# Optimization experiments

Hardware: AMD Instinct MI355X
Metric: run time of the kernel (lower is better)

The kernel has to match this reference:

```python
"""Two-layer hybrid decoder trunk with parallel head groups (Hymba-style).

Each layer is one mixer sub-layer. The normalised residual stream is adaLN-modulated by a
per-sequence conditioning vector c. A single combined input projection feeds two parallel
head groups:
  * group A: RWKV-7 time mixing (8 heads x 64) with data-dependent vector decay and a
    generalised delta-rule state update;
  * group B: forgetting attention, FoX (8 heads x 64): causal softmax attention with a
    cumulative log-forget-gate bias, evaluated over 128-query blocks.
The projection also produces a SiLU gate path of the full mixing width (Mamba-style). Branch
outputs are concatenated over head groups, multiplied by the SiLU gate, and passed through a
single output projection. The residual update is DeepNorm post-LN:
  x <- LN(alpha * x + (1 + gate_c) * sublayer(x)).

Inputs:
  x : (BATCH, SEQ, D_MODEL) float32
  c : (BATCH, D_MODEL) float32
  per-layer parameters stacked on a leading DEPTH axis.
Output:
  (BATCH, SEQ, D_MODEL)
"""
import jax, jax.numpy as jnp
from jax import lax

D_MODEL = 1024
BATCH = 2
SEQ = 16384
DEPTH = 2

HEAD_DIM = 64
RWKV_WIDTH = D_MODEL // 2
FOX_WIDTH = D_MODEL - RWKV_WIDTH
MIX_WIDTH = RWKV_WIDTH + FOX_WIDTH
RWKV_HEADS = RWKV_WIDTH // HEAD_DIM
FOX_HEADS = FOX_WIDTH // HEAD_DIM
DECAY_LORA = 64
ICLR_LORA = 64
Q_BLOCK = 128
LN_EPS = 1e-5
GN_EPS = 64e-5
DEEPNORM_ALPHA = (2 * DEPTH) ** 0.25
DEEPNORM_BETA = (8 * DEPTH) ** -0.25

RW_R0 = 0
RW_K0 = RW_R0 + RWKV_WIDTH
RW_V0 = RW_K0 + RWKV_WIDTH
RW_WD0 = RW_V0 + RWKV_WIDTH
RW_AD0 = RW_WD0 + DECAY_LORA
RW_END = RW_AD0 + ICLR_LORA
FX_Q0 = RW_END
FX_K0 = FX_Q0 + FOX_WIDTH
FX_V0 = FX_K0 + FOX_WIDTH
FX_F0 = FX_V0 + FOX_WIDTH
FX_END = FX_F0 + FOX_HEADS
GATE0 = FX_END
P_TOTAL = GATE0 + MIX_WIDTH


def _layer_norm(x, g, b, eps=LN_EPS):
    x32 = x.astype(jnp.float32)
    mu = jnp.mean(x32, axis=-1, keepdims=True)
    var = jnp.mean(jnp.square(x32 - mu), axis=-1, keepdims=True)
    return ((x32 - mu) * lax.rsqrt(var + eps)).astype(x.dtype) * g + b


def _rwkv7_scan(r, decay, k, v, kk, kka):
    """RWKV-7 recurrence. All inputs (B, T, H, N) float32.
    S_t = S_{t-1} diag(w_t) - (S_{t-1} kk_t)(kk_t*a_t)^T + v_t k_t^T ;  y_t = S_t r_t
    S: (B, H, N_v, N_k)."""
    B, T, H, N = r.shape

    def step(S, inp):
        r_t, w_t, k_t, v_t, kk_t, b_t = inp
        sa = jnp.einsum('bhvk,bhk->bhv', S, kk_t)
        S = (S * w_t[:, :, None, :]
             - sa[..., None] * b_t[:, :, None, :]
             + v_t[..., None] * k_t[:, :, None, :])
        y = jnp.einsum('bhvk,bhk->bhv', S, r_t)
        return S, y

    S0 = jnp.zeros((B, H, N, N), jnp.float32)
    xs = (jnp.moveaxis(r, 1, 0), jnp.moveaxis(decay, 1, 0), jnp.moveaxis(k, 1, 0),
          jnp.moveaxis(v, 1, 0), jnp.moveaxis(kk, 1, 0), jnp.moveaxis(kka, 1, 0))
    _, ys = lax.scan(step, S0, xs)
    return jnp.moveaxis(ys, 0, 1)


def _fox_attention(q, k, v, log_f):
    """Forgetting attention. q,k,v: (B, T, H, D); log_f: (B, T, H) float32.
    logit[t,s] = q_t.k_s/sqrt(D) + sum_{s<j<=t} log f_j, causal; swept in Q_BLOCK query blocks."""
    B, T, H, D = q.shape
    qh = q.transpose(0, 2, 1, 3)
    kh = k.transpose(0, 2, 1, 3)
    vh = v.transpose(0, 2, 1, 3)
    cum = jnp.cumsum(log_f, axis=1).transpose(0, 2, 1)
    key_pos = jnp.arange(T)
    scale = D ** -0.5

    def block(i):
        start = i * Q_BLOCK
        qb = lax.dynamic_slice_in_dim(qh, start, Q_BLOCK, axis=2)
        cb = lax.dynamic_slice_in_dim(cum, start, Q_BLOCK, axis=2)
        s = (jnp.einsum('bhqd,bhkd->bhqk', qb, kh).astype(jnp.float32) * scale
             + cb[..., None] - cum[:, :, None, :])
        q_pos = start + jnp.arange(Q_BLOCK)
        s = jnp.where(q_pos[:, None] >= key_pos[None, :], s, -jnp.inf)
        p = jax.nn.softmax(s, axis=-1)
        return jnp.einsum('bhqk,bhkd->bhqd', p.astype(vh.dtype), vh)

    out = lax.map(block, jnp.arange(T // Q_BLOCK))
    return out.transpose(1, 0, 3, 2, 4).reshape(B, T, H * D)


def _hybrid_layer(x, c, w_ada, b_ada, w_in, rwkv_mix, w0, w_up, a0, a_up, k_k, k_a, r_k,
                  gn_g, gn_b, fox_bf, w_out, ln_g, ln_b):
    B, T, _ = x.shape
    mod = c @ w_ada + b_ada
    shift, scale, gate = jnp.split(mod, 3, axis=-1)
    h = x * (1.0 + scale[:, None, :]) + shift[:, None, :]

    proj = h @ w_in

    rw = proj[..., :RW_END]
    rw_prev = jnp.pad(rw, ((0, 0), (1, 0), (0, 0)))[:, :-1]
    rw = rw + (rw_prev - rw) * rwkv_mix
    hs = (B, T, RWKV_HEADS, HEAD_DIM)
    r = rw[..., RW_R0:RW_K0].astype(jnp.float32)
    k = rw[..., RW_K0:RW_V0].astype(jnp.float32)
    v = rw[..., RW_V0:RW_WD0].astype(jnp.float32)
    w_low = rw[..., RW_WD0:RW_AD0].astype(jnp.float32)
    a_low = rw[..., RW_AD0:RW_END].astype(jnp.float32)
    w_log = -jax.nn.softplus(-(w0 + jnp.tanh(w_low) @ w_up)) - 0.5
    decay = jnp.exp(-jnp.exp(w_log))
    a = jax.nn.sigmoid(a0 + a_low @ a_up)
    kk = (k * k_k).reshape(hs)
    kk = kk / jnp.maximum(jnp.sqrt(jnp.sum(kk * kk, axis=-1, keepdims=True)), 1e-12)
    k = k * (1.0 + (a - 1.0) * k_a)
    r_h, k_h, v_h, a_h = r.reshape(hs), k.reshape(hs), v.reshape(hs), a.reshape(hs)
    y_a = _rwkv7_scan(r_h, decay.reshape(hs), k_h, v_h, kk, kk * a_h)
    mu = jnp.mean(y_a, axis=-1, keepdims=True)
    var = jnp.mean(jnp.square(y_a - mu), axis=-1, keepdims=True)
    y_a = ((y_a - mu) * lax.rsqrt(var + GN_EPS)).reshape(B, T, RWKV_WIDTH) * gn_g + gn_b
    bonus = jnp.sum(r_h * k_h * r_k.reshape(RWKV_HEADS, HEAD_DIM), axis=-1, keepdims=True) * v_h
    y_a = (y_a + bonus.reshape(B, T, RWKV_WIDTH)).astype(x.dtype)

    fs = (B, T, FOX_HEADS, HEAD_DIM)
    q_f = proj[..., FX_Q0:FX_K0].reshape(fs)
    k_f = proj[..., FX_K0:FX_V0].reshape(fs)
    v_f = proj[..., FX_V0:FX_F0].reshape(fs)
    log_f = jax.nn.log_sigmoid(proj[..., FX_F0:FX_END].astype(jnp.float32) + fox_bf)
    y_b = _fox_attention(q_f, k_f, v_f, log_f).astype(x.dtype)

    g_path = jax.nn.silu(proj[..., GATE0:P_TOTAL])
    y = jnp.concatenate([y_a, y_b], axis=-1) * g_path
    out = y @ w_out

    return _layer_norm(DEEPNORM_ALPHA * x + (1.0 + gate[:, None, :]) * out, ln_g, ln_b)


def setup_inputs(seed: int = 0) -> dict:
    key = jax.random.key(seed)
    ks = jax.random.split(key, 24)
    f32 = jnp.float32
    nrm = lambda k, shape, s: (jax.random.normal(k, shape, f32) * s)

    x = jax.random.normal(ks[0], (BATCH, SEQ, D_MODEL), f32)
    c = jax.random.normal(ks[1], (BATCH, D_MODEL), f32)
    emb_ln_g = 1.0 + nrm(ks[2], (D_MODEL,), 0.02)
    emb_ln_b = nrm(ks[3], (D_MODEL,), 0.02)

    w_ada = nrm(ks[4], (DEPTH, D_MODEL, 3 * D_MODEL), 0.1 * D_MODEL ** -0.5)
    b_ada = nrm(ks[5], (DEPTH, 3 * D_MODEL), 0.01)
    col_scale = (jnp.ones((P_TOTAL,), f32)
                 .at[RW_V0:RW_WD0].set(DEEPNORM_BETA)
                 .at[FX_V0:FX_F0].set(DEEPNORM_BETA))
    w_in = nrm(ks[6], (DEPTH, D_MODEL, P_TOTAL), D_MODEL ** -0.5) * col_scale
    rwkv_mix = jax.random.uniform(ks[7], (DEPTH, RW_END), f32)
    w0 = jax.random.uniform(ks[8], (DEPTH, RWKV_WIDTH), f32, -6.0, -1.0)
    w_up = nrm(ks[9], (DEPTH, DECAY_LORA, RWKV_WIDTH), 0.1 * DECAY_LORA ** -0.5)
    a0 = nrm(ks[10], (DEPTH, RWKV_WIDTH), 0.1)
    a_up = nrm(ks[11], (DEPTH, ICLR_LORA, RWKV_WIDTH), 0.1 * ICLR_LORA ** -0.5)
    k_k = 0.85 + nrm(ks[12], (DEPTH, RWKV_WIDTH), 0.02)
    k_a = 1.0 + nrm(ks[13], (DEPTH, RWKV_WIDTH), 0.02)
    r_k = nrm(ks[14], (DEPTH, RWKV_WIDTH), 0.1)
    gn_g = 1.0 + nrm(ks[15], (DEPTH, RWKV_WIDTH), 0.02)
    gn_b = nrm(ks[16], (DEPTH, RWKV_WIDTH), 0.02)
    fox_bf = 3.0 + nrm(ks[17], (DEPTH, FOX_HEADS), 0.5)
    w_out = nrm(ks[18], (DEPTH, MIX_WIDTH, D_MODEL), MIX_WIDTH ** -0.5) * DEEPNORM_BETA
    ln_g = 1.0 + nrm(ks[19], (DEPTH, D_MODEL), 0.02)
    ln_b = nrm(ks[20], (DEPTH, D_MODEL), 0.02)
    return {"x": x, "c": c, "emb_ln_g": emb_ln_g, "emb_ln_b": emb_ln_b,
            "w_ada": w_ada, "b_ada": b_ada, "w_in": w_in, "rwkv_mix": rwkv_mix,
            "w0": w0, "w_up": w_up, "a0": a0, "a_up": a_up, "k_k": k_k, "k_a": k_a,
            "r_k": r_k, "gn_g": gn_g, "gn_b": gn_b, "fox_bf": fox_bf, "w_out": w_out,
            "ln_g": ln_g, "ln_b": ln_b}


def reference(x, c, emb_ln_g, emb_ln_b, w_ada, b_ada, w_in, rwkv_mix, w0, w_up, a0, a_up,
              k_k, k_a, r_k, gn_g, gn_b, fox_bf, w_out, ln_g, ln_b):
    h = _layer_norm(x, emb_ln_g, emb_ln_b)
    for l in range(DEPTH):
        h = _hybrid_layer(h, c, w_ada[l], b_ada[l], w_in[l], rwkv_mix[l], w0[l], w_up[l],
                          a0[l], a_up[l], k_k[l], k_a[l], r_k[l], gn_g[l], gn_b[l],
                          fox_bf[l], w_out[l], ln_g[l], ln_b[l])
    return h
```

## Files before the change

### kernel.hip

```cpp
#include <hip/hip_runtime.h>
#include <cstdio>
#include <cstdint>
namespace pg8 {
#define PG8_LAS __attribute__((address_space(3)))
typedef unsigned short bf16_t;
typedef short bf16x8 __attribute__((ext_vector_type(8)));
typedef float f32x4 __attribute__((ext_vector_type(4)));
typedef unsigned u32x4 __attribute__((ext_vector_type(4)));
constexpr int BM = 256, BK = 64, HALF = 128, HTB = HALF * BK * 2  , STAGE_BYTES = 8 * HTB, NXCD = 8, WGM = 8;

__host__ __device__ __forceinline__ int lds_byte(int r, int c) { const int st = (r >> 4) * 2 + (c >> 5), rr = r & 15, cc = c & 31, ob = rr * 64 + cc * 2; return st * 1024 + (ob ^ (((ob >> 9) & 1) << 5)); }
__host__ __device__ __forceinline__ void stage_rc(int b, int& R, int& C) { const int st = b / 1024, sb = b % 1024, swz = sb ^ (((sb >> 9) & 1) << 5); R = (st >> 1) * 16 + swz / 64; C = (st & 1) * 32 + (swz % 64) / 2; }
__host__ __device__ __forceinline__ int perm32(int rho) { const int n = rho >> 4, i = rho & 15; return 8 * (i >> 2) + 4 * n + (i & 3); }

struct Unit { int pm, pn; };
struct Gemm { const bf16_t* A; const bf16_t* Bt; int M, N, K; };

struct StaticOrder {
    int nM, nN, nwg, G, c;
    __host__ __device__ void init(int M, int N, int G_, int c_) { nM = M / BM; nN = N / BM; nwg = nM * nN; G = G_; c = c_; }
    __host__ __device__ bool next(int i, Unit& u) const {
        const long L = (long)i * G + c; if (L >= nwg) return false;
        int wgid = (int)L; { const int q = nwg / NXCD, r = nwg % NXCD, xcd = wgid % NXCD, off = wgid / NXCD; wgid = (xcd < r ? xcd * (q + 1) : r * (q + 1) + (xcd - r) * q) + off; }
        const int nig = WGM * nN, gid = wgid / nig, fm = gid * WGM, gsz = (nM - fm) < WGM ? (nM - fm) : WGM;
// ... 134 lines not shown
        if constexpr (!Epi::AFTER_DRAIN) { E(acc, cur, wr, wc, fr, fq); S.done(cur); }
        if (!has_next) break;
#pragma unroll
        for (int a = 0; a < 2; ++a)
#pragma unroll
            for (int b = 0; b < 2; ++b)
#pragma unroll
                for (int m = 0; m < 4; ++m)
#pragma unroll
                    for (int n = 0; n < 2; ++n) acc[a][b][m][n] = (f32x4){0.f, 0.f, 0.f, 0.f};
        cur = nxt; cA = nA; cB = nB; ++ui;
        if constexpr (ALIGN_EPI) { if (wr == 1) PG8_BAR; }
    }
    PG8_WAIT_V(0);
    if constexpr (!ALIGN_EPI) { if (wr == 0) PG8_BAR; }
    PG8_BAR;
    if constexpr (Epi::AFTER_DRAIN) { E.fused(acc, cur, wr, wc, fr, fq, lds, wid, lane); S.done(cur); }
#undef PG8_SA
#undef PG8_SB
#undef PG8_STAGE
#undef PG8_LDA
#undef PG8_LDB
#undef PG8_MMA
#undef PG8_WAIT_V
#undef PG8_WAIT_L
#undef PG8_BAR
#undef PG8_SCHED
}
}
#include <hip/hip_cooperative_groups.h>
namespace cg = cooperative_groups;
#define LAS __attribute__((address_space(3)))
typedef unsigned short bf16;
typedef float f32x4 __attribute__((ext_vector_type(4)));
typedef float f32x2 __attribute__((ext_vector_type(2)));
typedef float f32x16 __attribute__((ext_vector_type(16)));
typedef short bf16x8 __attribute__((ext_vector_type(8)));
typedef short s16x4 __attribute__((ext_vector_type(4)));
typedef unsigned u32x4 __attribute__((ext_vector_type(4)));
typedef unsigned u32x2 __attribute__((ext_vector_type(2)));
typedef __bf16 bf16x2_t __attribute__((ext_vector_type(2)));

constexpr int BATCH = 2, T = 16384, D = 1024, M = BATCH * T, DEPTH = 2;
constexpr int NPROJ = 4352, NSRC = 4232;
constexpr int LDA = 1280, LDV = 512, LDB = 2560;
constexpr float LN_EPS = 1e-5f, GN_EPS = 64e-5f;
constexpr float DN_ALPHA = 1.41421356237f;
constexpr float C2 = 0.125f * 1.4426950408889634f;
constexpr float L2E = 1.4426950408889634f;
constexpr size_t MiB = 1u << 20;
constexpr size_t WS_CTL = 0, CTL_ZERO_BYTES = 1 * MiB;
constexpr size_t WS_WIN = 2 * MiB, WS_WOUT = 20 * MiB, WS_CUM = 24 * MiB, WS_SCS = 25 * MiB, WS_SCN = 30 * MiB;
constexpr size_t WS_XN = WS_SCN, WS_YM = WS_SCN;
constexpr size_t WS_LORA = 29 * MiB;
constexpr size_t WS_PA = 190 * MiB, WS_YA = WS_PA, WS_PV = 270 * MiB, WS_PB = 302 * MiB, WS_VS = 462 * MiB, WS_FS = 494 * MiB, WS_SI = 502 * MiB, WS_END = 506 * MiB;
constexpr int CW_QUEUE = 64;
constexpr int CW_KMAX = 1024;
constexpr int CW_MOD = 16384;
constexpr int LDS_BYTES = 147456;
#ifndef PROBE_REP
#define PROBE_REP 0
#endif

__device__ __forceinline__ unsigned f2bf(float f) { unsigned u = __builtin_bit_cast(unsigned, f); return (u + 0x7fffu + ((u >> 16) & 1u)) >> 16; }
__device__ __forceinline__ unsigned pk2(float lo, float hi) { return f2bf(lo) | (f2bf(hi) << 16); }
__device__ __forceinline__ float bf2f(unsigned short v) { return __uint_as_float(((unsigned)v) << 16); }
__device__ __forceinline__ float bflo(unsigned w) { return __uint_as_float(w << 16); }
__device__ __forceinline__ float bfhi(unsigned w) { return __uint_as_float(w & 0xffff0000u); }
__device__ __forceinline__ unsigned cvtpk(float lo, float hi) { f32x2 v = {lo, hi}; bf16x2_t b = __builtin_convertvector(v, bf16x2_t); return __builtin_bit_cast(unsigned, b); }
__device__ __forceinline__ float row16_sum(float x) {
    x += __uint_as_float(__builtin_amdgcn_update_dpp(0, __float_as_uint(x), 0xB1, 0xF, 0xF, true));
    x += __uint_as_float(__builtin_amdgcn_update_dpp(0, __float_as_uint(x), 0x4E, 0xF, 0xF, true));
    x += __uint_as_float(__builtin_amdgcn_update_dpp(0, __float_as_uint(x), 0x141, 0xF, 0xF, true));
    x += __uint_as_float(__builtin_amdgcn_update_dpp(0, __float_as_uint(x), 0x140, 0xF, 0xF, true));
    return x;
}
__device__ __forceinline__ float wave_sum(float v) { v = row16_sum(v); v += __shfl_xor(v, 16); v += __shfl_xor(v, 32); return v; }
__device__ __forceinline__ float fast_sigmoid(float x) { return 1.f / (1.f + __expf(-x)); }

struct Args { const float* in[21]; float* out; unsigned char* ws; };

struct EpiProj {
    static constexpr bool PERM = true, AFTER_DRAIN = false;
    bf16 *PA, *PVb, *PB;
    __device__ __forceinline__ void operator()(const pg8::f32x4 (&acc)[2][2][4][2], const pg8::Unit& u, int wr, int wc, int fr, int fq) const {
        const int row0 = u.pm * 256 + wr * 64 + fr; const int pn = u.pn;
        bf16* base; int ldc, colt; float sc = 1.f; bool act = false;
        if (pn < 4) { base = PA; ldc = LDA; colt = pn * 256; }
        else if (pn < 6) { base = PVb; ldc = LDV; colt = (pn - 4) * 256; }
        else if (pn == 6) { base = PA; ldc = LDA; colt = 1024; }
        else { base = PB; ldc = LDB; colt = (pn - 7) * 256; if (pn < 9) sc = C2; if (pn >= 13) act = true; }
        const int col0 = colt + wc * 32 + 8 * fq;
#pragma unroll
        for (int ai = 0; ai < 2; ++ai)
#pragma unroll
            for (int m = 0; m < 4; ++m) { bf16* rowp = base + (size_t)(row0 + ai * 128 + m * 16) * ldc + col0;
#pragma unroll
                for (int bj = 0; bj < 2; ++bj) { pg8::f32x4 v0 = acc[ai][bj][m][0], v1 = acc[ai][bj][m][1];
                    if (act) {
#pragma unroll
                        for (int e = 0; e < 4; ++e) { v0[e] = v0[e] * fast_sigmoid(v0[e]); v1[e] = v1[e] * fast_sigmoid(v1[e]); } }
                    v0 = v0 * sc; v1 = v1 * sc; u32x4 w; w.x = cvtpk(v0[0], v0[1]); w.y = cvtpk(v0[2], v0[3]); w.z = cvtpk(v1[0], v1[1]); w.w = cvtpk(v1[2], v1[3]);
                    *(u32x4*)(rowp + bj * 128) = w; } }
    }
};
struct EpiOut {
// ... 83 lines not shown
        for (int u = 0; u < 2; ++u) { const int m = m0 + u;
            const float rstd = 1.f / sqrtf(s2[u] * (1.f / D) + LN_EPS);
            f32x4* o = (f32x4*)(dst + (size_t)m * D) + lane;
            const int b = m >= T ? 1 : 0;
#pragma unroll
            for (int j = 0; j < 4; ++j) { const f32x4 hv = v[u][j] * rstd * gv[j] + bv[j]; o[64 * j] = hv;
                if (modn) { const f32x4 sh = ((const f32x4*)(modn + b * 3072))[lane + 64 * j], sc = ((const f32x4*)(modn + b * 3072 + 1024))[lane + 64 * j];
                    const f32x4 y = hv * (sc + 1.0f) + sh; u32x2 w; w.x = pk2(y.x, y.y); w.y = pk2(y.z, y.w);
                    *((u32x2*)(xn + (size_t)m * D) + lane + 64 * j) = w; } } }
    }
}
__device__ __forceinline__ int crow(int r, int hi) { return (r & 3) + 8 * (r >> 2) + 4 * hi; }
__device__ __forceinline__ float tanh_fast(float x) { const float e = __expf(2.f * x); return 1.f - 2.f / (e + 1.f); }
__device__ __forceinline__ void cum_kmax(const Args& a, LAS unsigned char* lds, int l, int bh, int tid, int lane, int wave) {
    const int b = bh >> 3, h = bh & 7;
    const bf16* PA = (const bf16*)(a.ws + WS_PA); const bf16* PB = (const bf16*)(a.ws + WS_PB);
    float* cum = (float*)(a.ws + WS_CUM) + (size_t)bh * T;
    const float bf = a.in[17][l * 8 + h];
    LAS float* red = (LAS float*)lds;
    const int t0 = tid * 32;
    float s = 0.f, kmx = 0.f;
#pragma unroll 1
    for (int i = 0; i < 32; ++i) { const size_t m = (size_t)b * T + t0 + i;
        const float z = bf2f(PA[m * LDA + 1152 + h]) + bf;
        const float lf = fminf(z, 0.f) - log1pf(__expf(-fabsf(z)));
        s += lf; cum[t0 + i] = s;
        const u32x4* kr = (const u32x4*)(PB + m * LDB + 512 + h * 64); float q = 0.f;
#pragma unroll
        for (int c = 0; c < 8; ++c) { const u32x4 w = kr[c];
            q += bflo(w.x) * bflo(w.x) + bfhi(w.x) * bfhi(w.x) + bflo(w.y) * bflo(w.y) + bfhi(w.y) * bfhi(w.y) + bflo(w.z) * bflo(w.z) + bfhi(w.z) * bfhi(w.z) + bflo(w.w) * bflo(w.w) + bfhi(w.w) * bfhi(w.w); }
        kmx = fmaxf(kmx, q); }
    red[tid] = s;
#pragma unroll
    for (int o = 1; o < 64; o <<= 1) kmx = fmaxf(kmx, __shfl_xor(kmx, o));
    if (lane == 0) red[512 + wave] = kmx;
    __syncthreads();
    if (tid == 0) { float run = 0.f; for (int i = 0; i < 512; ++i) { const float v = red[i]; red[i] = run; run += v; }
        float k = 0.f; for (int i = 0; i < 8; ++i) k = fmaxf(k, red[512 + i]);
        ((float*)(a.ws + WS_CTL))[CW_KMAX + 16 * l + bh] = sqrtf(k); }
    __syncthreads();
    const float off = red[tid];
#pragma unroll 1
    for (int i = 0; i < 32; ++i) cum[t0 + i] += off;
    __syncthreads();
}
__device__ __forceinline__ void prep_phase(const Args& a, LAS unsigned char* lds, int l, int tid, int lane, int wave, int G) {
    const bf16* PA = (const bf16*)(a.ws + WS_PA); const bf16* PV = (const bf16*)(a.ws + WS_PV);
    bf16* SCN = (bf16*)(a.ws + WS_SCN); float* SCS = (float*)(a.ws + WS_SCS); bf16* VS = (bf16*)(a.ws + WS_VS);
    LAS unsigned char* lowL = lds;
    LAS bf16* CL = (LAS bf16*)(lds + 16384);
    const int c = tid, h = wave, r32 = lane & 31, hi = lane >> 5;
    const bf16* LT = (const bf16*)(a.ws + WS_LORA) + (size_t)l * 2 * 512 * 64;
    const float* mix = a.in[7] + l * 1664;
    const float mix_r = mix[c], mix_k = mix[512 + c], mix_v = mix[1024 + c];
    const int ftok = tid >> 3, fi0 = (tid & 7) * 16;
    f32x4 mlow[4];
#pragma unroll
    for (int q = 0; q < 4; ++q) mlow[q] = *(const f32x4*)(mix + 1536 + fi0 + 4 * q);
    const float w0c = a.in[8][l * 512 + c], a0c = a.in[10][l * 512 + c], kkc = a.in[12][l * 512 + c], kac = a.in[13][l * 512 + c], rkc = a.in[14][l * 512 + c];
    unsigned* pq = (unsigned*)(a.ws + WS_CTL) + CW_QUEUE + 1024 + 64 * l;
    volatile LAS unsigned* ptask = (volatile LAS unsigned*)(lds + 140000);
    for (;;) {
        __syncthreads();
        if (tid == 0) ptask[0] = atomicAdd(pq, 1u);
        __syncthreads();
        const unsigned ptk = ptask[0];
        if (ptk >= 16u + (unsigned)(M / 64)) break;
        if (ptk < 16u) { cum_kmax(a, lds + 135168, l, (int)ptk, tid, lane, wave); continue; }
        const int chunk = (int)ptk - 16;
        const int m0 = chunk * 64, b = m0 >= T ? 1 : 0, t0 = m0 - b * T; const int bh = b * 8 + h;
        { const int m = m0 + ftok, t = t0 + ftok;
          const u32x4* cp = (const u32x4*)(PA + (size_t)m * LDA + 1024 + fi0);
          const u32x4 c0 = cp[0], c1 = cp[1]; u32x4 p0 = {0u, 0u, 0u, 0u}, p1 = p0;
          if (t > 0) { const u32x4* pp = (const u32x4*)(PA + (size_t)(m - 1) * LDA + 1024 + fi0); p0 = pp[0]; p1 = pp[1]; }
          float cur[16], prv[16];
          cur[0] = bflo(c0.x); cur[1] = bfhi(c0.x); cur[2] = bflo(c0.y); cur[3] = bfhi(c0.y); cur[4] = bflo(c0.z); cur[5] = bfhi(c0.z); cur[6] = bflo(c0.w); cur[7] = bfhi(c0.w);
          cur[8] = bflo(c1.x); cur[9] = bfhi(c1.x); cur[10] = bflo(c1.y); cur[11] = bfhi(c1.y); cur[12] = bflo(c1.z); cur[13] = bfhi(c1.z); cur[14] = bflo(c1.w); cur[15] = bfhi(c1.w);
          prv[0] = bflo(p0.x); prv[1] = bfhi(p0.x); prv[2] = bflo(p0.y); prv[3] = bfhi(p0.y); prv[4] = bflo(p0.z); prv[5] = bfhi(p0.z); prv[6] = bflo(p0.w); prv[7] = bfhi(p0.w);
          prv[8] = bflo(p1.x); prv[9] = bfhi(p1.x); prv[10] = bflo(p1.y); prv[11] = bfhi(p1.y); prv[12] = bflo(p1.z); prv[13] = bfhi(p1.z); prv[14] = bflo(p1.w); prv[15] = bfhi(p1.w);
#pragma unroll
          for (int q = 0; q < 16; ++q) { float val = cur[q] + (prv[q] - cur[q]) * mlow[q >> 2][q & 3]; if (fi0 < 64) val = tanh_fast(val); cur[q] = val; }
          u32x4 o0 = {cvtpk(cur[0], cur[1]), cvtpk(cur[2], cur[3]), cvtpk(cur[4], cur[5]), cvtpk(cur[6], cur[7])};
          u32x4 o1 = {cvtpk(cur[8], cur[9]), cvtpk(cur[10], cur[11]), cvtpk(cur[12], cur[13]), cvtpk(cur[14], cur[15])};
          const int ch = 2 * (tid & 7);
          *(LAS u32x4*)(lowL + ftok * 256 + ((ch ^ (ftok & 7)) << 4)) = o0; *(LAS u32x4*)(lowL + ftok * 256 + (((ch + 1) ^ (ftok & 7)) << 4)) = o1; }
        __syncthreads();
        float pr = 0.f, pk = 0.f, pv = 0.f;
        if (t0 > 0) { pr = bf2f(PA[(size_t)(m0 - 1) * LDA + c]); pk = bf2f(PA[(size_t)(m0 - 1) * LDA + 512 + c]); pv = bf2f(PV[(size_t)(m0 - 1) * LDV + c]); }
#pragma unroll 1
        for (int tr = 0; tr < 2; ++tr) {
            { f32x16 Cw0 = {}, Cw1 = {}, Ca0 = {}, Ca1 = {};
              const int trow = 32 * tr + r32;
              bf16x8 Bw[2][4], Ba[2][4];
#pragma unroll
              for (int tc = 0; tc < 2; ++tc)
#pragma unroll
                for (int sx = 0; sx < 4; ++sx) { const int n = 64 * h + 32 * tc + r32;
                    Bw[tc][sx] = __builtin_bit_cast(bf16x8, *(const u32x4*)(LT + (size_t)n * 64 + 16 * sx + 8 * hi));
                    Ba[tc][sx] = __builtin_bit_cast(bf16x8, *(const u32x4*)(LT + 512 * 64 + (size_t)n * 64 + 16 * sx + 8 * hi)); }
#pragma unroll
              for (int sx = 0; sx < 4; ++sx) {
                  const bf16x8 Aw = *(const LAS bf16x8*)(lowL + trow * 256 + (((2 * sx + hi) ^ (trow & 7)) << 4));
                  const bf16x8 Aa = *(const LAS bf16x8*)(lowL + trow * 256 + (((8 + 2 * sx + hi) ^ (trow & 7)) << 4));
                  Cw0 = __builtin_amdgcn_mfma_f32_32x32x16_bf16(Aw, Bw[0][sx], Cw0, 0, 0, 0); Cw1 = __builtin_amdgcn_mfma_f32_32x32x16_bf16(Aw, Bw[1][sx], Cw1, 0, 0, 0);
                  Ca0 = __builtin_amdgcn_mfma_f32_32x32x16_bf16(Aa, Ba[0][sx], Ca0, 0, 0, 0); Ca1 = __builtin_amdgcn_mfma_f32_32x32x16_bf16(Aa, Ba[1][sx], Ca1, 0, 0, 0); }
#pragma unroll
              for (int r = 0; r < 16; ++r) { LAS bf16* row = CL + crow(r, hi) * 1024 + 64 * h + r32;
                  row[0] = (bf16)f2bf(Cw0[r]); row[32] = (bf16)f2bf(Cw1[r]); row[512] = (bf16)f2bf(Ca0[r]); row[544] = (bf16)f2bf(Ca1[r]); } }
            __syncthreads();
#pragma unroll 1
            for (int g = 0; g < 4; ++g) {
                const int tl0 = g * 8, mg = m0 + 32 * tr + tl0, tg = t0 + 32 * tr + tl0;
                float cr[8], ck[8], cv[8];
#pragma unroll
                for (int tt = 0; tt < 8; ++tt) { cr[tt] = bf2f(PA[(size_t)(mg + tt) * LDA + c]); ck[tt] = bf2f(PA[(size_t)(mg + tt) * LDA + 512 + c]); cv[tt] = bf2f(PV[(size_t)(mg + tt) * LDV + c]); }
                float rr[8], kkr[8], kp[8], vv[8], av[8], omw[8], red[32];
#pragma unroll
                for (int tt = 0; tt < 8; ++tt) {
                    const float prr = tt ? cr[tt - 1] : pr, prk = tt ? ck[tt - 1] : pk, prv = tt ? cv[tt - 1] : pv;
                    const float r = cr[tt] + (prr - cr[tt]) * mix_r, k = ck[tt] + (prk - ck[tt]) * mix_k; vv[tt] = cv[tt] + (prv - cv[tt]) * mix_v;
                    const float wl = w0c + bf2f(CL[(tl0 + tt) * 1024 + c]), al = a0c + bf2f(CL[(tl0 + tt) * 1024 + 512 + c]);
                    const float z = -wl; const float sp = fmaxf(z, 0.f) + __logf(1.f + __expf(-fabsf(z)));
                    const float e = __expf(-sp - 0.5f); omw[tt] = 1.f - __expf(-e);
                    av[tt] = fast_sigmoid(al);
                    kkr[tt] = k * kkc; kp[tt] = k * (1.f + (av[tt] - 1.f) * kac); rr[tt] = r;
                    red[tt] = kkr[tt] * kkr[tt]; red[8 + tt] = kkr[tt] * av[tt] * r; red[16 + tt] = kp[tt] * r; red[24 + tt] = r * kp[tt] * rkc;
                }
                pr = cr[7]; pk = ck[7]; pv = cv[7];
#pragma unroll
                for (int i = 0; i < 32; ++i) red[i] = row16_sum(red[i]);
#pragma unroll
                for (int o = 16; o < 64; o <<= 1) {
#pragma unroll
                    for (int i = 0; i < 32; ++i) red[i] += __shfl_xor(red[i], o); }
#pragma unroll
                for (int tt = 0; tt < 8; ++tt) {
                    const float inv = 1.f / fmaxf(sqrtf(red[tt]), 1e-12f);
                    const float kk = kkr[tt] * inv, bbv = kk * av[tt], wr = (1.f - omw[tt]) * rr[tt];
                    bf16* rec = SCN + ((size_t)bh * T + tg + tt) * 320 + lane;
                    rec[0] = (bf16)f2bf(kk); rec[64] = (bf16)f2bf(wr); rec[128] = (bf16)f2bf(omw[tt]); rec[192] = (bf16)f2bf(bbv); rec[256] = (bf16)f2bf(kp[tt]);
                    VS[(size_t)(mg + tt) * 512 + c] = (bf16)f2bf(vv[tt]);
                    if (lane == 0) { f32x4 sc = {red[8 + tt] * inv, red[16 + tt], red[24 + tt], 0.f}; *(f32x4*)(SCS + ((size_t)bh * T + tg + tt) * 4) = sc; }
                }
            }
            __syncthreads();
        }
    }
    __syncthreads();
}

__device__ __forceinline__ float dppf(float x, const int ctrl_sel) {
    unsigned u = __float_as_uint(x), r;
    if (ctrl_sel == 0) r = __builtin_amdgcn_update_dpp(0, u, 0xB1, 0xF, 0xF, true);
    else if (ctrl_sel == 1) r = __builtin_amdgcn_update_dpp(0, u, 0x4E, 0xF, 0xF, true);
    else r = __builtin_amdgcn_update_dpp(0, u, 0x141, 0xF, 0xF, true);
    return __uint_as_float(r);
}
__device__ __forceinline__ float red8(float x) { x += dppf(x, 0); x += dppf(x, 1); x += dppf(x, 2); return x; }
constexpr int SC_CH = 32, SC_STEP = 1024, SC_BUF = SC_CH * SC_STEP, SC_VOFF = 2 * SC_BUF, SC_SOFF = SC_VOFF + 2 * SC_CH * 64 * 4, SC_ROWB = SC_SOFF + 2 * SC_CH * 16;
constexpr int NSEG = 16, SEGLEN = T / NSEG;
typedef float f32x4m __attribute__((ext_vector_type(4)));
template <bool PASSC> __device__ __forceinline__ void scan_task(const Args& a, LAS unsigned char* lds, int bh, int seg, int tid, int lane, int wave, unsigned* cntp) {
    const int b = bh >> 3, h = bh & 7;
    const int t0 = seg * SEGLEN;
    const bf16* SCN = (const bf16*)(a.ws + WS_SCN) + ((size_t)bh * T + t0) * 320;
    const float* SCS = (const float*)(a.ws + WS_SCS) + ((size_t)bh * T + t0) * 4;
    const bf16* VS = (const bf16*)(a.ws + WS_VS) + ((size_t)b * T + t0) * 512 + h * 64;
    float* YA = (float*)(a.ws + WS_YA) + ((size_t)b * T + t0) * 512 + h * 64;
    float* FSb = (float*)(a.ws + WS_FS) + (size_t)bh * NSEG * 128 * 64;
    constexpr int NCH = SEGLEN / SC_CH;
    const int n16 = lane & 15, g = lane >> 4;
    const bool ident = !PASSC && wave >= 4;
    const bool active = PASSC ? (wave < 4) : true;
    const int row = 16 * (wave & 3) + n16;
    f32x4 Sf[4];
#pragma unroll
    for (int i = 0; i < 4; ++i) Sf[i] = (f32x4){0.f, 0.f, 0.f, 0.f};
    __syncthreads();
    if constexpr (PASSC) {
        if (active && seg > 0) { const float* SIp = (const float*)(a.ws + WS_SI) + ((size_t)(bh * NSEG + seg) * 64 + row) * 64 + 4 * g;
#pragma unroll
            for (int t4 = 0; t4 < 4; ++t4) Sf[t4] = *(const f32x4*)(SIp + 16 * t4); }
    } else if (ident) {
#pragma unroll
        for (int i = 0; i < 4; ++i)
#pragma unroll
            for (int e = 0; e < 4; ++e) Sf[i][e] = (16 * i + 4 * g + e == row) ? 1.f : 0.f;
    }
    u32x4 mreg[2], breg, kreg; u32x4 vreg = {0u, 0u, 0u, 0u}; f32x4 sreg;
    auto gload = [&](int c) {
        const u32x4* src = (const u32x4*)(SCN + (size_t)c * SC_CH * 320);
        { const int st = tid / 24, q = tid - st * 24; mreg[0] = src[st * 40 + q]; }
        if (tid < 256) { const int jj = 512 + tid, st = jj / 24, q = jj - st * 24; mreg[1] = src[st * 40 + q];
            const int s2 = tid >> 3, e8 = tid & 7; breg = src[s2 * 40 + 24 + e8]; kreg = src[s2 * 40 + 32 + e8]; }
        if (tid < 256) vreg = *(const u32x4*)(VS + (size_t)(c * SC_CH + (tid >> 3)) * 512 + (tid & 7) * 8);
        else if (tid < 288) sreg = *(const f32x4*)(SCS + (size_t)(c * SC_CH + (tid - 256)) * 4);
    };
    auto lwrite = [&](int c) {
        LAS unsigned char* bp = lds + (c & 1) * SC_BUF;
// ... 73 lines not shown
    }
    if constexpr (PASSC) yflush(NCH - 1);
    if constexpr (!PASSC) { float* fp = FSb + ((size_t)seg * 128 + (ident ? 64 : 0) + row) * 64 + 4 * g;
#pragma unroll
        for (int t4 = 0; t4 < 4; ++t4) *(f32x4*)(fp + 16 * t4) = Sf[t4];
        volatile LAS unsigned* lastf = (volatile LAS unsigned*)(lds + 140064);
        __threadfence();
        __syncthreads();
        if (tid == 0) lastf[0] = atomicAdd(cntp, 1u);
        __syncthreads();
        if (lastf[0] == (unsigned)(NSEG - 2)) {
            __threadfence();
            LAS float* rowb = (LAS float*)(lds + SC_ROWB);
            LAS float* pbuf = (LAS float*)lds;
            float* SIb = (float*)(a.ws + WS_SI) + (size_t)bh * NSEG * 64 * 64;
            const int crow_ = tid >> 3, kq = (tid & 7) * 8;
            f32x4 c0 = {0.f, 0.f, 0.f, 0.f}, c1 = c0, pr0, pr1;
            { const float* Pk = FSb + ((size_t)0 * 128 + 64 + crow_) * 64 + kq; pr0 = __builtin_nontemporal_load((const f32x4*)Pk); pr1 = __builtin_nontemporal_load((const f32x4*)(Pk + 4)); }
            for (int k = 0; k < NSEG - 1; ++k) {
                const float* Uk = FSb + ((size_t)k * 128 + crow_) * 64 + kq;
                f32x4 a0 = __builtin_nontemporal_load((const f32x4*)Uk), a1 = __builtin_nontemporal_load((const f32x4*)(Uk + 4));
                *(LAS f32x4*)(rowb + crow_ * 64 + kq) = c0; *(LAS f32x4*)(rowb + crow_ * 64 + kq + 4) = c1;
                *(LAS f32x4*)(pbuf + crow_ * 64 + kq) = pr0; *(LAS f32x4*)(pbuf + crow_ * 64 + kq + 4) = pr1;
                __syncthreads();
                if (k + 2 < NSEG) { const float* Pn = FSb + ((size_t)(k + 1) * 128 + 64 + crow_) * 64 + kq; pr0 = __builtin_nontemporal_load((const f32x4*)Pn); pr1 = __builtin_nontemporal_load((const f32x4*)(Pn + 4)); }
                if (k > 0) {
#pragma unroll 4
                    for (int jj = 0; jj < 64; ++jj) { const float sj = rowb[crow_ * 64 + jj]; a0 += *(const LAS f32x4*)(pbuf + jj * 64 + kq) * sj; a1 += *(const LAS f32x4*)(pbuf + jj * 64 + kq + 4) * sj; } }
                c0 = a0; c1 = a1;
                float* sp_ = SIb + ((size_t)(k + 1) * 64 + crow_) * 64 + kq; *(f32x4*)sp_ = c0; *(f32x4*)(sp_ + 4) = c1;
                __syncthreads();
            }
        }
    }
}

typedef short v4i16_t __attribute__((ext_vector_type(4)));
__device__ __forceinline__ s16x4 vtr(const LAS unsigned char* p) { return __builtin_bit_cast(s16x4, __builtin_amdgcn_ds_read_tr16_b64_v4i16((LAS v4i16_t*)p)); }
constexpr int AT_KS = 0, AT_VS = 9216, AT_BIAS = 18432, AT_WSF = 18688, AT_FLAG = 19712, AT_TASK = 140000;
__device__ __forceinline__ void attn_unit(const Args& a, LAS unsigned char* lds, int l, int bh, int qb, int tid, int lane, int wid) {
    const int b = bh >> 3, h = bh & 7, r32 = lane & 31, hi = lane >> 5;
    const int q0 = qb * 256;
    bf16* PB = (bf16*)(a.ws + WS_PB);
    const float* cumh = (const float*)(a.ws + WS_CUM) + (size_t)bh * T;
    const float kmax = ((const float*)(a.ws + WS_CTL))[CW_KMAX + 16 * l + bh];
    const size_t rowbase = (size_t)b * T;
    const bf16* Qp = PB + (rowbase + q0 + wid * 32 + r32) * LDB + h * 64;
    bf16x8 qr[4]; float qs = 0.f;
#pragma unroll
    for (int d0 = 0; d0 < 4; ++d0) { const u32x4 w = *(const u32x4*)(Qp + d0 * 16 + hi * 8); qr[d0] = __builtin_bit_cast(bf16x8, w);
        qs += bflo(w.x) * bflo(w.x) + bfhi(w.x) * bfhi(w.x) + bflo(w.y) * bflo(w.y) + bfhi(w.y) * bfhi(w.y) + bflo(w.z) * bflo(w.z) + bfhi(w.z) * bfhi(w.z) + bflo(w.w) * bflo(w.w) + bfhi(w.w) * bfhi(w.w); }
    qs += __shfl_xor(qs, 32);
    const float qbound = sqrtf(qs) * kmax * 1.01f + 0.01f;
    const float ref = cumh[q0 + 255];
    const int srow = tid >> 3, sch = tid & 7;
    const bf16* Kg = PB + rowbase * LDB + 512 + h * 64 + sch * 8; const bf16* Vg = Kg + 512;
    LAS unsigned char* Ks = lds + AT_KS; LAS unsigned char* Vs = lds + AT_VS; LAS float* biasL = (LAS float*)(lds + AT_BIAS);
    LAS float* wsf = (LAS float*)(lds + AT_WSF) + wid * 32; volatile LAS unsigned* flag = (volatile LAS unsigned*)(lds + AT_FLAG);
    if (tid < 3) flag[tid] = 0u;
    float m = -INFINITY, lsum = 0.f; f32x16 o0 = {}, o1 = {};
    u32x4 kreg, vreg; float breg = 0.f, bnx = 0.f;
    int j = qb * 4 + 3;
    { kreg = *(const u32x4*)(Kg + (size_t)(64 * j + srow) * LDB); vreg = *(const u32x4*)(Vg + (size_t)(64 * j + srow) * LDB);
      if (tid < 64) breg = (ref - cumh[64 * j + tid]) * L2E; bnx = j > 0 ? (ref - cumh[64 * j - 1]) * L2E : 0.f; }
    const int q4 = (lane & 15) >> 2, p4 = lane & 3, blk = (lane >> 4) & 1;
    const int qrow = q0 + wid * 32 + r32;
    int it = 0;
    __syncthreads();
    for (;;) {
        *(LAS u32x4*)(Ks + srow * 144 + sch * 16) = kreg; *(LAS u32x4*)(Vs + srow * 144 + sch * 16) = vreg; if (tid < 64) biasL[tid] = breg;
        const float bnx_cur = bnx;
        __syncthreads();
        if (j > 0) { const int jn = j - 1;
            kreg = *(const u32x4*)(Kg + (size_t)(64 * jn + srow) * LDB); vreg = *(const u32x4*)(Vg + (size_t)(64 * jn + srow) * LDB);
            if (tid < 64) breg = (ref - cumh[64 * jn + tid]) * L2E; bnx = jn > 0 ? (ref - cumh[64 * jn - 1]) * L2E : 0.f; }
        if (64 * j <= q0 + 32 * wid + 31) {
            f32x16 p0 = {}, p1 = {};
#pragma unroll
            for (int d0 = 0; d0 < 4; ++d0) {
                const bf16x8 k0 = *(const LAS bf16x8*)(Ks + r32 * 144 + d0 * 32 + hi * 16);
                const bf16x8 k1 = *(const LAS bf16x8*)(Ks + (32 + r32) * 144 + d0 * 32 + hi * 16);
                p0 = __builtin_amdgcn_mfma_f32_32x32x16_bf16(k0, qr[d0], p0, 0, 0, 0);
                p1 = __builtin_amdgcn_mfma_f32_32x32x16_bf16(k1, qr[d0], p1, 0, 0, 0); }
#pragma unroll
            for (int g = 0; g < 4; ++g) { const f32x4 b0 = *(const LAS f32x4*)(biasL + 8 * g + 4 * hi), b1 = *(const LAS f32x4*)(biasL + 32 + 8 * g + 4 * hi);
#pragma unroll
                for (int e = 0; e < 4; ++e) { p0[4 * g + e] += b0[e]; p1[4 * g + e] += b1[e]; } }
            if (64 * j + 63 > q0 + 32 * wid) {
#pragma unroll
                for (int r = 0; r < 16; ++r) { const int kv = 64 * j + crow(r, hi); if (kv > qrow) p0[r] = -INFINITY; if (kv + 32 > qrow) p1[r] = -INFINITY; } }
            float mx = fmaxf(p0[0], p1[0]);
#pragma unroll
            for (int r = 1; r < 16; ++r) mx = fmaxf(mx, fmaxf(p0[r], p1[r]));
            mx = fmaxf(mx, __shfl_xor(mx, 32));
            const float mnew = fmaxf(m, mx); const float f = __builtin_amdgcn_exp2f(m - mnew); m = mnew;
            float rs = 0.f;
#pragma unroll
            for (int r = 0; r < 16; ++r) { p0[r] = __builtin_amdgcn_exp2f(p0[r] - mnew); p1[r] = __builtin_amdgcn_exp2f(p1[r] - mnew); rs += p0[r] + p1[r]; }
            lsum = lsum * f + rs;
            if (__any(f != 1.f)) {
                if (hi == 0) wsf[r32] = f;
                asm volatile("s_waitcnt lgkmcnt(0)" ::: "memory");
#pragma unroll
                for (int r = 0; r < 16; ++r) { const float fr = wsf[crow(r, hi)]; o0[r] *= fr; o1[r] *= fr; }
            }
            u32x4 pw[4];
            pw[0] = (u32x4){cvtpk(p0[0], p0[1]), cvtpk(p0[2], p0[3]), cvtpk(p0[4], p0[5]), cvtpk(p0[6], p0[7])};
            pw[1] = (u32x4){cvtpk(p0[8], p0[9]), cvtpk(p0[10], p0[11]), cvtpk(p0[12], p0[13]), cvtpk(p0[14], p0[15])};
            pw[2] = (u32x4){cvtpk(p1[0], p1[1]), cvtpk(p1[2], p1[3]), cvtpk(p1[4], p1[5]), cvtpk(p1[6], p1[7])};
            pw[3] = (u32x4){cvtpk(p1[8], p1[9]), cvtpk(p1[10], p1[11]), cvtpk(p1[12], p1[13]), cvtpk(p1[14], p1[15])};
#pragma unroll
            for (int s = 0; s < 4; ++s) { const int kvb = 16 * (s & 1) + 32 * (s >> 1);
                const LAS unsigned char* va = Vs + (kvb + 4 * hi + q4) * 144 + (16 * blk + 4 * p4) * 2;
                const s16x4 l0 = vtr(va), h0 = vtr(va + 8 * 144), l1 = vtr(va + 64), h1 = vtr(va + 8 * 144 + 64);
                const bf16x8 vf0 = {l0[0], l0[1], l0[2], l0[3], h0[0], h0[1], h0[2], h0[3]}, vf1 = {l1[0], l1[1], l1[2], l1[3], h1[0], h1[1], h1[2], h1[3]};
                const bf16x8 pa = __builtin_bit_cast(bf16x8, pw[s]);
                o0 = __builtin_amdgcn_mfma_f32_32x32x16_bf16(pa, vf0, o0, 0, 0, 0);
                o1 = __builtin_amdgcn_mfma_f32_32x32x16_bf16(pa, vf1, o1, 0, 0, 0); }
        }
        if (j == 0) break;
        const bool need = (qbound + bnx_cur > m - 40.f);
        if (tid == 0) flag[(it + 1) % 3] = 0u;
        if (__any(need) && lane == 0) flag[it % 3] = 1u;
        __syncthreads();
        const unsigned cont = flag[it % 3];
        if (!cont) break;
        --j; ++it;
    }
// ... 151 lines not shown
```

Measured before the change: 3.362 ms.

## Fuse FoX log-forget cumsum and key-norm max into prep chunks; vectorize RWKV prep

Drops the 16 separate cum_kmax tasks, which did a serial global cumsum per head. Each 64-token prep chunk now computes a local log-forget cumsum and key-norm max, writes per-chunk totals plus an atomicMax. The attention kernel rebuilds the chunk offsets with a wave-level scan. The RWKV prep path is also vectorized so each thread handles 4 channels and 2 tokens, with packed bf16 stores and a shorter reduction over 16 lanes. This removes a serial bottleneck and reduction work, at the cost of an extra prefix scan per attention tile and a dependence on atomicMax over float bits, which is valid only for non-negative values.

```diff
diff --git a/kernel.hip b/kernel.hip
--- a/kernel.hip
+++ b/kernel.hip
@@ -210,6 +210,7 @@
 constexpr size_t WS_CTL = 0, CTL_ZERO_BYTES = 1 * MiB;
 constexpr size_t WS_WIN = 2 * MiB, WS_WOUT = 20 * MiB, WS_CUM = 24 * MiB, WS_SCS = 25 * MiB, WS_SCN = 30 * MiB;
 constexpr size_t WS_XN = WS_SCN, WS_YM = WS_SCN;
+constexpr size_t WS_CSUM = 29 * MiB + 512 * 1024;
 constexpr size_t WS_LORA = 29 * MiB;
 constexpr size_t WS_PA = 190 * MiB, WS_YA = WS_PA, WS_PV = 270 * MiB, WS_PB = 302 * MiB, WS_VS = 462 * MiB, WS_FS = 494 * MiB, WS_SI = 502 * MiB, WS_END = 506 * MiB;
 constexpr int CW_QUEUE = 64;
@@ -399,12 +400,13 @@
     const int c = tid, h = wave, r32 = lane & 31, hi = lane >> 5;
     const bf16* LT = (const bf16*)(a.ws + WS_LORA) + (size_t)l * 2 * 512 * 64;
     const float* mix = a.in[7] + l * 1664;
-    const float mix_r = mix[c], mix_k = mix[512 + c], mix_v = mix[1024 + c];
+    const int qc = tid & 127, tsel = tid >> 7, c4 = 4 * qc, hq = qc >> 4;
+    const f32x4 mix_r = *(const f32x4*)(mix + c4), mix_k = *(const f32x4*)(mix + 512 + c4), mix_v = *(const f32x4*)(mix + 1024 + c4);
     const int ftok = tid >> 3, fi0 = (tid & 7) * 16;
     f32x4 mlow[4];
 #pragma unroll
     for (int q = 0; q < 4; ++q) mlow[q] = *(const f32x4*)(mix + 1536 + fi0 + 4 * q);
-    const float w0c = a.in[8][l * 512 + c], a0c = a.in[10][l * 512 + c], kkc = a.in[12][l * 512 + c], kac = a.in[13][l * 512 + c], rkc = a.in[14][l * 512 + c];
+    const f32x4 w0c = *(const f32x4*)(a.in[8] + l * 512 + c4), a0c = *(const f32x4*)(a.in[10] + l * 512 + c4), kkc = *(const f32x4*)(a.in[12] + l * 512 + c4), kac = *(const f32x4*)(a.in[13] + l * 512 + c4), rkc = *(const f32x4*)(a.in[14] + l * 512 + c4);
     unsigned* pq = (unsigned*)(a.ws + WS_CTL) + CW_QUEUE + 1024 + 64 * l;
     volatile LAS unsigned* ptask = (volatile LAS unsigned*)(lds + 140000);
     for (;;) {
@@ -412,10 +414,18 @@
         if (tid == 0) ptask[0] = atomicAdd(pq, 1u);
         __syncthreads();
         const unsigned ptk = ptask[0];
-        if (ptk >= 16u + (unsigned)(M / 64)) break;
-        if (ptk < 16u) { cum_kmax(a, lds + 135168, l, (int)ptk, tid, lane, wave); continue; }
-        const int chunk = (int)ptk - 16;
+        if (ptk >= (unsigned)(M / 64)) break;
+        const int chunk = (int)ptk;
         const int m0 = chunk * 64, b = m0 >= T ? 1 : 0, t0 = m0 - b * T; const int bh = b * 8 + h;
+        LAS float* lfL = (LAS float*)(lds + 81920); LAS float* kqL = (LAS float*)(lds + 83968);
+        { const int tkn = tid >> 3, hd = tid & 7; const size_t m = (size_t)m0 + tkn;
+          const float z = bf2f(PA[m * LDA + 1152 + hd]) + a.in[17][l * 8 + hd];
+          lfL[hd * 64 + tkn] = fminf(z, 0.f) - __logf(1.f + __expf(-fabsf(z)));
+          const u32x4* kr = (const u32x4*)((const bf16*)(a.ws + WS_PB) + m * LDB + 512 + hd * 64); float q = 0.f;
+#pragma unroll
+          for (int cc = 0; cc < 8; ++cc) { const u32x4 w = kr[cc];
+              q += bflo(w.x) * bflo(w.x) + bfhi(w.x) * bfhi(w.x) + bflo(w.y) * bflo(w.y) + bfhi(w.y) * bfhi(w.y) + bflo(w.z) * bflo(w.z) + bfhi(w.z) * bfhi(w.z) + bflo(w.w) * bflo(w.w) + bfhi(w.w) * bfhi(w.w); }
+          kqL[hd * 64 + tkn] = q; }
         { const int m = m0 + ftok, t = t0 + ftok;
           const u32x4* cp = (const u32x4*)(PA + (size_t)m * LDA + 1024 + fi0);
           const u32x4 c0 = cp[0], c1 = cp[1]; u32x4 p0 = {0u, 0u, 0u, 0u}, p1 = p0;
@@ -432,8 +442,10 @@
           const int ch = 2 * (tid & 7);
           *(LAS u32x4*)(lowL + ftok * 256 + ((ch ^ (ftok & 7)) << 4)) = o0; *(LAS u32x4*)(lowL + ftok * 256 + (((ch + 1) ^ (ftok & 7)) << 4)) = o1; }
         __syncthreads();
-        float pr = 0.f, pk = 0.f, pv = 0.f;
-        if (t0 > 0) { pr = bf2f(PA[(size_t)(m0 - 1) * LDA + c]); pk = bf2f(PA[(size_t)(m0 - 1) * LDA + 512 + c]); pv = bf2f(PV[(size_t)(m0 - 1) * LDV + c]); }
+        if (tid < 8) { float run = 0.f, kmx = 0.f;
+            for (int tt = 0; tt < 64; ++tt) { run += lfL[tid * 64 + tt]; lfL[tid * 64 + tt] = run; kmx = fmaxf(kmx, kqL[tid * 64 + tt]); }
+            ((float*)(a.ws + WS_CSUM))[(b * 8 + tid) * 256 + (t0 >> 6)] = run;
+            atomicMax((unsigned*)(a.ws + WS_CTL) + CW_KMAX + 16 * l + b * 8 + tid, __float_as_uint(sqrtf(kmx))); }
 #pragma unroll 1
         for (int tr = 0; tr < 2; ++tr) {
             { f32x16 Cw0 = {}, Cw1 = {}, Ca0 = {}, Ca1 = {};
@@ -455,43 +467,50 @@
               for (int r = 0; r < 16; ++r) { LAS bf16* row = CL + crow(r, hi) * 1024 + 64 * h + r32;
                   row[0] = (bf16)f2bf(Cw0[r]); row[32] = (bf16)f2bf(Cw1[r]); row[512] = (bf16)f2bf(Ca0[r]); row[544] = (bf16)f2bf(Ca1[r]); } }
             __syncthreads();
+#define UNP4(dst, u2) do { dst[0] = bflo(u2.x); dst[1] = bfhi(u2.x); dst[2] = bflo(u2.y); dst[3] = bfhi(u2.y); } while (0)
 #pragma unroll 1
             for (int g = 0; g < 4; ++g) {
-                const int tl0 = g * 8, mg = m0 + 32 * tr + tl0, tg = t0 + 32 * tr + tl0;
-                float cr[8], ck[8], cv[8];
-#pragma unroll
-                for (int tt = 0; tt < 8; ++tt) { cr[tt] = bf2f(PA[(size_t)(mg + tt) * LDA + c]); ck[tt] = bf2f(PA[(size_t)(mg + tt) * LDA + 512 + c]); cv[tt] = bf2f(PV[(size_t)(mg + tt) * LDV + c]); }
-                float rr[8], kkr[8], kp[8], vv[8], av[8], omw[8], red[32];
-#pragma unroll
-                for (int tt = 0; tt < 8; ++tt) {
-                    const float prr = tt ? cr[tt - 1] : pr, prk = tt ? ck[tt - 1] : pk, prv = tt ? cv[tt - 1] : pv;
-                    const float r = cr[tt] + (prr - cr[tt]) * mix_r, k = ck[tt] + (prk - ck[tt]) * mix_k; vv[tt] = cv[tt] + (prv - cv[tt]) * mix_v;
-                    const float wl = w0c + bf2f(CL[(tl0 + tt) * 1024 + c]), al = a0c + bf2f(CL[(tl0 + tt) * 1024 + 512 + c]);
-                    const float z = -wl; const float sp = fmaxf(z, 0.f) + __logf(1.f + __expf(-fabsf(z)));
-                    const float e = __expf(-sp - 0.5f); omw[tt] = 1.f - __expf(-e);
-                    av[tt] = fast_sigmoid(al);
-                    kkr[tt] = k * kkc; kp[tt] = k * (1.f + (av[tt] - 1.f) * kac); rr[tt] = r;
-                    red[tt] = kkr[tt] * kkr[tt]; red[8 + tt] = kkr[tt] * av[tt] * r; red[16 + tt] = kp[tt] * r; red[24 + tt] = r * kp[tt] * rkc;
+                const int tl0 = g * 8 + 2 * tsel, mg = m0 + 32 * tr + tl0, tg = t0 + 32 * tr + tl0;
+                u32x2 rr_[3], rk_[3], rv_[3];
+#pragma unroll
+                for (int u = 0; u < 3; ++u) { const int m = mg - 1 + u;
+                    if (u > 0 || tg > 0) { rr_[u] = *(const u32x2*)(PA + (size_t)m * LDA + c4); rk_[u] = *(const u32x2*)(PA + (size_t)m * LDA + 512 + c4); rv_[u] = *(const u32x2*)(PV + (size_t)m * LDV + c4); }
+                    else { rr_[u] = (u32x2){0u, 0u}; rk_[u] = rr_[u]; rv_[u] = rr_[u]; } }
+                f32x4 fr[3], fk[3], fv[3];
+#pragma unroll
+                for (int u = 0; u < 3; ++u) { UNP4(fr[u], rr_[u]); UNP4(fk[u], rk_[u]); UNP4(fv[u], rv_[u]); }
+                f32x4 r4[2], kkr[2], kp[2], vv[2], av[2], omw[2]; float red[8];
+#pragma unroll
+                for (int u = 0; u < 2; ++u) {
+                    r4[u] = fr[u + 1] + (fr[u] - fr[u + 1]) * mix_r; const f32x4 k4 = fk[u + 1] + (fk[u] - fk[u + 1]) * mix_k; vv[u] = fv[u + 1] + (fv[u] - fv[u + 1]) * mix_v;
+                    const u32x2 cw = *(const LAS u32x2*)(CL + (tl0 + u) * 1024 + c4), ca = *(const LAS u32x2*)(CL + (tl0 + u) * 1024 + 512 + c4);
+                    f32x4 wl, al; UNP4(wl, cw); UNP4(al, ca); wl = wl + w0c; al = al + a0c;
+#pragma unroll
+                    for (int e = 0; e < 4; ++e) { const float z = -wl[e]; const float sp = fmaxf(z, 0.f) + __logf(1.f + __expf(-fabsf(z)));
+                        const float ee = __expf(-sp - 0.5f); omw[u][e] = 1.f - __expf(-ee); av[u][e] = fast_sigmoid(al[e]); }
+                    kkr[u] = k4 * kkc; kp[u] = k4 * ((av[u] - 1.0f) * kac + 1.0f);
+                    const f32x4 q0 = kkr[u] * kkr[u], q1 = kkr[u] * av[u] * r4[u], q2 = kp[u] * r4[u], q3 = r4[u] * kp[u] * rkc;
+                    red[u] = (q0[0] + q0[1]) + (q0[2] + q0[3]); red[2 + u] = (q1[0] + q1[1]) + (q1[2] + q1[3]); red[4 + u] = (q2[0] + q2[1]) + (q2[2] + q2[3]); red[6 + u] = (q3[0] + q3[1]) + (q3[2] + q3[3]);
                 }
-                pr = cr[7]; pk = ck[7]; pv = cv[7];
-#pragma unroll
-                for (int i = 0; i < 32; ++i) red[i] = row16_sum(red[i]);
-#pragma unroll
-                for (int o = 16; o < 64; o <<= 1) {
-#pragma unroll
-                    for (int i = 0; i < 32; ++i) red[i] += __shfl_xor(red[i], o); }
-#pragma unroll
-                for (int tt = 0; tt < 8; ++tt) {
-                    const float inv = 1.f / fmaxf(sqrtf(red[tt]), 1e-12f);
-                    const float kk = kkr[tt] * inv, bbv = kk * av[tt], wr = (1.f - omw[tt]) * rr[tt];
-                    bf16* rec = SCN + ((size_t)bh * T + tg + tt) * 320 + lane;
-                    rec[0] = (bf16)f2bf(kk); rec[64] = (bf16)f2bf(wr); rec[128] = (bf16)f2bf(omw[tt]); rec[192] = (bf16)f2bf(bbv); rec[256] = (bf16)f2bf(kp[tt]);
-                    VS[(size_t)(mg + tt) * 512 + c] = (bf16)f2bf(vv[tt]);
-                    if (lane == 0) { f32x4 sc = {red[8 + tt] * inv, red[16 + tt], red[24 + tt], 0.f}; *(f32x4*)(SCS + ((size_t)bh * T + tg + tt) * 4) = sc; }
+#pragma unroll
+                for (int i = 0; i < 8; ++i) red[i] = row16_sum(red[i]);
+#pragma unroll
+                for (int u = 0; u < 2; ++u) {
+                    const float inv = 1.f / fmaxf(sqrtf(red[u]), 1e-12f);
+                    const f32x4 kk = kkr[u] * inv, bbv = kk * av[u], wr = (1.0f - omw[u]) * r4[u];
+                    const int bhq = b * 8 + hq;
+                    bf16* rec = SCN + ((size_t)bhq * T + tg + u) * 320 + (c4 & 63);
+                    *(u32x2*)(rec) = (u32x2){pk2(kk[0], kk[1]), pk2(kk[2], kk[3])}; *(u32x2*)(rec + 64) = (u32x2){pk2(wr[0], wr[1]), pk2(wr[2], wr[3])};
+                    *(u32x2*)(rec + 128) = (u32x2){pk2(omw[u][0], omw[u][1]), pk2(omw[u][2], omw[u][3])}; *(u32x2*)(rec + 192) = (u32x2){pk2(bbv[0], bbv[1]), pk2(bbv[2], bbv[3])};
+                    *(u32x2*)(rec + 256) = (u32x2){pk2(kp[u][0], kp[u][1]), pk2(kp[u][2], kp[u][3])};
+                    *(u32x2*)(VS + (size_t)(mg + u) * 512 + c4) = (u32x2){pk2(vv[u][0], vv[u][1]), pk2(vv[u][2], vv[u][3])};
+                    if ((lane & 15) == 0) { f32x4 sc = {red[2 + u] * inv, red[4 + u], red[6 + u], 0.f}; *(f32x4*)(SCS + ((size_t)bhq * T + tg + u) * 4) = sc; }
                 }
             }
+#undef UNP4
             __syncthreads();
         }
+        { const int tkn = tid >> 3, hd = tid & 7; ((float*)(a.ws + WS_CUM))[(size_t)(b * 8 + hd) * T + t0 + tkn] = lfL[hd * 64 + tkn]; }
     }
     __syncthreads();
 }
@@ -671,7 +690,19 @@
         qs += bflo(w.x) * bflo(w.x) + bfhi(w.x) * bfhi(w.x) + bflo(w.y) * bflo(w.y) + bfhi(w.y) * bfhi(w.y) + bflo(w.z) * bflo(w.z) + bfhi(w.z) * bfhi(w.z) + bflo(w.w) * bflo(w.w) + bfhi(w.w) * bfhi(w.w); }
     qs += __shfl_xor(qs, 32);
     const float qbound = sqrtf(qs) * kmax * 1.01f + 0.01f;
-    const float ref = cumh[q0 + 255];
+    LAS float* offL = (LAS float*)(lds + 20480);
+    { __syncthreads();
+      if (wid == 0) { const float* cs = (const float*)(a.ws + WS_CSUM) + bh * 256; const int ntile = qb * 4 + 4;
+          f32x4 v4 = {0.f, 0.f, 0.f, 0.f};
+#pragma unroll
+          for (int i = 0; i < 4; ++i) if (4 * lane + i < ntile) v4[i] = cs[4 * lane + i];
+          const float tot = (v4[0] + v4[1]) + (v4[2] + v4[3]); float inc = tot;
+#pragma unroll
+          for (int o = 1; o < 64; o <<= 1) { const float up = __shfl_up(inc, o); if (lane >= o) inc += up; }
+          float ex = inc - tot;
+          offL[4 * lane] = ex; ex += v4[0]; offL[4 * lane + 1] = ex; ex += v4[1]; offL[4 * lane + 2] = ex; ex += v4[2]; offL[4 * lane + 3] = ex; }
+      __syncthreads(); }
+    const float ref = cumh[q0 + 255] + offL[(q0 + 255) >> 6];
     const int srow = tid >> 3, sch = tid & 7;
     const bf16* Kg = PB + rowbase * LDB + 512 + h * 64 + sch * 8; const bf16* Vg = Kg + 512;
     LAS unsigned char* Ks = lds + AT_KS; LAS unsigned char* Vs = lds + AT_VS; LAS float* biasL = (LAS float*)(lds + AT_BIAS);
@@ -681,7 +712,7 @@
     u32x4 kreg, vreg; float breg = 0.f, bnx = 0.f;
     int j = qb * 4 + 3;
     { kreg = *(const u32x4*)(Kg + (size_t)(64 * j + srow) * LDB); vreg = *(const u32x4*)(Vg + (size_t)(64 * j + srow) * LDB);
-      if (tid < 64) breg = (ref - cumh[64 * j + tid]) * L2E; bnx = j > 0 ? (ref - cumh[64 * j - 1]) * L2E : 0.f; }
+      if (tid < 64) breg = (ref - (cumh[64 * j + tid] + offL[j])) * L2E; bnx = j > 0 ? (ref - (cumh[64 * j - 1] + offL[j - 1])) * L2E : 0.f; }
     const int q4 = (lane & 15) >> 2, p4 = lane & 3, blk = (lane >> 4) & 1;
     const int qrow = q0 + wid * 32 + r32;
     int it = 0;
@@ -692,7 +723,7 @@
         __syncthreads();
         if (j > 0) { const int jn = j - 1;
             kreg = *(const u32x4*)(Kg + (size_t)(64 * jn + srow) * LDB); vreg = *(const u32x4*)(Vg + (size_t)(64 * jn + srow) * LDB);
-            if (tid < 64) breg = (ref - cumh[64 * jn + tid]) * L2E; bnx = jn > 0 ? (ref - cumh[64 * jn - 1]) * L2E : 0.f; }
+            if (tid < 64) breg = (ref - (cumh[64 * jn + tid] + offL[jn])) * L2E; bnx = jn > 0 ? (ref - (cumh[64 * jn - 1] + offL[jn - 1])) * L2E : 0.f; }
         if (64 * j <= q0 + 32 * wid + 31) {
             f32x16 p0 = {}, p1 = {};
 #pragma unroll
```

After: 3.154 ms. 6.2% less time.
